# Optimization experiments

Hardware: AMD Instinct MI355X
Metric: run time of the kernel (lower is better)

The kernel has to match this reference:

```python
import jax, jax.numpy as jnp
from jax import lax

D_MODEL = 1024
BATCH = 8
SEQ = 2048
DEPTH = 2
DEC_BATCH = 32
DEC_SEQ = 64
PAST_LEN = 2048

CHUNK = 64
N_MIXERS = 2
N_GLA_LAYERS = (DEPTH + 1) // 2
N_FOX_LAYERS = DEPTH // 2

GLA_HEADS = 4
GLA_DK = D_MODEL // 2 // GLA_HEADS
GLA_DV = D_MODEL // GLA_HEADS
GLA_HK = GLA_HEADS * GLA_DK
GLA_HV = GLA_HEADS * GLA_DV
GLA_GATE_RANK = 16
GLA_GATE_TAU = 16.0
GLA_IN = 2 * GLA_HK + 2 * GLA_HV + GLA_GATE_RANK

FOX_HEADS = 16
FOX_HD = D_MODEL // FOX_HEADS
FOX_HW = FOX_HEADS * FOX_HD
FOX_IN = 3 * FOX_HW + FOX_HEADS
FOX_QBLOCK = 128
FOX_FORGET_BIAS_INIT = 3.0

D_FF = -(-8 * D_MODEL // (3 * 256)) * 256
EPS = 1e-6
MASK_VALUE = -1e30


def rmsnorm(x, g):
    xf = x.astype(jnp.float32)
    y = xf * lax.rsqrt(jnp.mean(xf * xf, axis=-1, keepdims=True) + EPS)
    return (y * g.astype(jnp.float32)).astype(x.dtype)


def swiglu(h, w_in, w_down):
    gu = h @ w_in
    gate, up = jnp.split(gu, [D_FF], axis=-1)
    return (jax.nn.silu(gate) * up) @ w_down


def gla_recurrence(q, k, v, g, s0):
    B, T = q.shape[:2]
    n = -(-T // CHUNK)
    pad = n * CHUNK - T

    def pad_t(a):
        return jnp.pad(a, ((0, 0), (0, pad), (0, 0), (0, 0)))

    def to_blocks(a):
        return a.reshape(B, n, CHUNK, a.shape[2], a.shape[3]).transpose(1, 0, 3, 2, 4)

    qc = to_blocks(pad_t(q)).astype(jnp.float32)
    kc = to_blocks(pad_t(k)).astype(jnp.float32)
    vc = to_blocks(pad_t(v)).astype(jnp.float32)
    gc = to_blocks(pad_t(g)).astype(jnp.float32)
    b = jnp.cumsum(gc, axis=3)
    b_last = b[:, :, :, -1:, :]
    qe = qc * jnp.exp(b) * (GLA_DK ** -0.5)
    ke = kc * jnp.exp(-b)
    kd = kc * jnp.exp(b_last - b)
    causal = jnp.tril(jnp.ones((CHUNK, CHUNK), dtype=bool))
    a = jnp.where(causal, jnp.einsum('nbhtd,nbhsd->nbhts', qe, ke), 0.0)
    o_intra = jnp.einsum('nbhts,nbhsv->nbhtv', a, vc)

    def step(s, xs):
        qe_c, kd_c, v_c, dec_c = xs
        o = jnp.einsum('bhtd,bhdv->bhtv', qe_c, s)
        s = s * dec_c[..., None] + jnp.einsum('bhsd,bhsv->bhdv', kd_c, v_c)
        return s, o

    s_fin, o_inter = lax.scan(step, s0.astype(jnp.float32),
                              (qe, kd, vc, jnp.exp(b_last[:, :, :, 0, :])))
    o = (o_intra + o_inter).transpose(1, 0, 3, 2, 4).reshape(B, n * CHUNK, GLA_HEADS, GLA_DV)[:, :T]
    return o.astype(q.dtype), s_fin.astype(s0.dtype)


def gla_mixer(h, s0, w_in, w_g2, b_g, norm_g, w_out):
    B, T, _ = h.shape
    proj = h @ w_in
    q, k, v, r, gl = jnp.split(proj, [GLA_HK, 2 * GLA_HK, 2 * GLA_HK + GLA_HV, 2 * GLA_HK + 2 * GLA_HV], axis=-1)
    q = q.reshape(B, T, GLA_HEADS, GLA_DK)
    k = k.reshape(B, T, GLA_HEADS, GLA_DK)
    v = v.reshape(B, T, GLA_HEADS, GLA_DV)
    g = (jax.nn.log_sigmoid((gl @ w_g2 + b_g).astype(jnp.float32)) / GLA_GATE_TAU)
    g = g.reshape(B, T, GLA_HEADS, GLA_DK)
    o, s = gla_recurrence(q, k, v, g, s0)
    o = rmsnorm(o, norm_g.reshape(GLA_HEADS, GLA_DV)).reshape(B, T, GLA_HV)
    return (o * jax.nn.silu(r)) @ w_out, s


def fox_attend(q, k, v, c_q, c_k, q_pos, k_pos):
    s = jnp.einsum('bqhd,bkhd->bhqk', q, k).astype(jnp.float32) * (FOX_HD ** -0.5)
    bias = c_q.transpose(0, 2, 1)[:, :, :, None] - c_k.transpose(0, 2, 1)[:, :, None, :]
    mask = k_pos[None, :] <= q_pos[:, None]
    p = jax.nn.softmax(jnp.where(mask, s + bias, MASK_VALUE), axis=-1)
    return jnp.einsum('bhqk,bkhd->bqhd', p.astype(v.dtype), v)


def fox_project(h, w_in, b_f):
    B, T, _ = h.shape
    proj = h @ w_in
    q, k, v, fl = jnp.split(proj, [FOX_HW, 2 * FOX_HW, 3 * FOX_HW], axis=-1)
    q = q.reshape(B, T, FOX_HEADS, FOX_HD)
    k = k.reshape(B, T, FOX_HEADS, FOX_HD)
    v = v.reshape(B, T, FOX_HEADS, FOX_HD)
    logf = jax.nn.log_sigmoid((fl + b_f).astype(jnp.float32))
    return q, k, v, logf


def fox_mixer_prompt(h, w_in, b_f, w_out):
    B, T, _ = h.shape
    q, k, v, logf = fox_project(h, w_in, b_f)
    c = jnp.cumsum(logf, axis=1)
    nb = T // FOX_QBLOCK
    qb = q.reshape(B, nb, FOX_QBLOCK, FOX_HEADS, FOX_HD).transpose(1, 0, 2, 3, 4)
    cb = c.reshape(B, nb, FOX_QBLOCK, FOX_HEADS).transpose(1, 0, 2, 3)
    pos = jnp.arange(T, dtype=jnp.int32)
    pb = pos.reshape(nb, FOX_QBLOCK)
    o = lax.map(lambda xs: fox_attend(xs[0], k, v, xs[1], c, xs[2], pos), (qb, cb, pb))
    o = o.transpose(1, 0, 2, 3, 4).reshape(B, T, FOX_HW)
    return o @ w_out, k, v, logf.astype(h.dtype)


def fox_mixer_sample(h, k_cache, v_cache, logf_cache, w_in, b_f, w_out):
    B, S, _ = h.shape
    P = k_cache.shape[1]
    q, k, v, logf = fox_project(h, w_in, b_f)
    k_all = jnp.concatenate([k_cache.astype(k.dtype), k], axis=1)
    v_all = jnp.concatenate([v_cache.astype(v.dtype), v], axis=1)
    c = jnp.cumsum(jnp.concatenate([logf_cache.astype(jnp.float32), logf], axis=1), axis=1)
    k_pos = jnp.arange(P + S, dtype=jnp.int32)
    q_pos = P + jnp.arange(S, dtype=jnp.int32)
    o = fox_attend(q, k_all, v_all, c[:, P:], c, q_pos, k_pos).reshape(B, S, FOX_HW)
    return o @ w_out, k, v, logf.astype(h.dtype)


def setup_inputs(seed: int = 0) -> dict:
    key = jax.random.key(seed)
    ks = jax.random.split(key, 24)
    nrm = lambda k, shape, scale: jax.random.normal(k, shape, jnp.float32) * scale
    return {
        "x_prompt": nrm(ks[0], (BATCH, SEQ, D_MODEL), 1.0),
        "x_sample": nrm(ks[1], (DEC_BATCH, DEC_SEQ, D_MODEL), 1.0),
        "state_gla": nrm(ks[2], (N_GLA_LAYERS, DEC_BATCH, GLA_HEADS, GLA_DK, GLA_DV), 0.5),
        "cache_fox_k": nrm(ks[3], (N_FOX_LAYERS, DEC_BATCH, PAST_LEN, FOX_HEADS, FOX_HD), 1.0),
        "cache_fox_v": nrm(ks[4], (N_FOX_LAYERS, DEC_BATCH, PAST_LEN, FOX_HEADS, FOX_HD), 1.0),
        "cache_fox_logf": jax.nn.log_sigmoid(FOX_FORGET_BIAS_INIT + nrm(ks[5], (N_FOX_LAYERS, DEC_BATCH, PAST_LEN, FOX_HEADS), 1.0)),
        "norm_mix": 1.0 + nrm(ks[6], (DEPTH, D_MODEL), 0.02),
        "gla_w_in": nrm(ks[7], (N_GLA_LAYERS, D_MODEL, GLA_IN), D_MODEL ** -0.5),
        "gla_w_g2": nrm(ks[8], (N_GLA_LAYERS, GLA_GATE_RANK, GLA_HK), GLA_GATE_RANK ** -0.5),
        "gla_b_g": nrm(ks[9], (N_GLA_LAYERS, GLA_HK), 0.1),
        "gla_norm": 1.0 + nrm(ks[10], (N_GLA_LAYERS, GLA_HV), 0.02),
        "gla_w_out": nrm(ks[11], (N_GLA_LAYERS, GLA_HV, D_MODEL), GLA_HV ** -0.5),
        "fox_w_in": nrm(ks[12], (N_FOX_LAYERS, D_MODEL, FOX_IN), D_MODEL ** -0.5),
        "fox_b_f": FOX_FORGET_BIAS_INIT + nrm(ks[13], (N_FOX_LAYERS, FOX_HEADS), 0.1),
        "fox_w_out": nrm(ks[14], (N_FOX_LAYERS, FOX_HW, D_MODEL), FOX_HW ** -0.5),
        "norm_ffn": 1.0 + nrm(ks[15], (DEPTH, D_MODEL), 0.02),
        "ffn_w_in": nrm(ks[16], (DEPTH, D_MODEL, 2 * D_FF), D_MODEL ** -0.5),
        "ffn_w_down": nrm(ks[17], (DEPTH, D_FF, D_MODEL), D_FF ** -0.5),
        "norm_final": 1.0 + nrm(ks[18], (D_MODEL,), 0.02),
    }


def reference(x_prompt, x_sample, state_gla, cache_fox_k, cache_fox_v, cache_fox_logf,
              norm_mix, gla_w_in, gla_w_g2, gla_b_g, gla_norm, gla_w_out,
              fox_w_in, fox_b_f, fox_w_out, norm_ffn, ffn_w_in, ffn_w_down, norm_final):
    xp, xs = x_prompt, x_sample
    gla_sp, gla_ss = [], []
    fox_kp, fox_vp, fox_fp, fox_ks, fox_vs, fox_fs = [], [], [], [], [], []
    for i in range(DEPTH):
        j = i // N_MIXERS
        hp = rmsnorm(xp, norm_mix[i])
        hs = rmsnorm(xs, norm_mix[i])
        if i % N_MIXERS == 0:
            s0 = jnp.zeros((xp.shape[0], GLA_HEADS, GLA_DK, GLA_DV), xp.dtype)
            op, sp = gla_mixer(hp, s0, gla_w_in[j], gla_w_g2[j], gla_b_g[j], gla_norm[j], gla_w_out[j])
            os_, ss = gla_mixer(hs, state_gla[j], gla_w_in[j], gla_w_g2[j], gla_b_g[j], gla_norm[j], gla_w_out[j])
            gla_sp.append(sp)
            gla_ss.append(ss)
        else:
            op, kp, vp, fp = fox_mixer_prompt(hp, fox_w_in[j], fox_b_f[j], fox_w_out[j])
            os_, ks_, vs_, fs_ = fox_mixer_sample(hs, cache_fox_k[j], cache_fox_v[j], cache_fox_logf[j],
                                                 fox_w_in[j], fox_b_f[j], fox_w_out[j])
            fox_kp.append(kp); fox_vp.append(vp); fox_fp.append(fp)
            fox_ks.append(ks_); fox_vs.append(vs_); fox_fs.append(fs_)
        xp = xp + op
        xs = xs + os_
        xp = xp + swiglu(rmsnorm(xp, norm_ffn[i]), ffn_w_in[i], ffn_w_down[i])
        xs = xs + swiglu(rmsnorm(xs, norm_ffn[i]), ffn_w_in[i], ffn_w_down[i])
    y_prompt = rmsnorm(xp, norm_final)
    y_sample = rmsnorm(xs, norm_final)
    gla_state_p = jnp.stack(gla_sp, axis=0)
    gla_state_s = jnp.stack(gla_ss, axis=0)
    fox_k_p = jnp.stack(fox_kp, axis=0)
    fox_v_p = jnp.stack(fox_vp, axis=0)
    fox_logf_p = jnp.stack(fox_fp, axis=0)
    fox_k_s = jnp.stack(fox_ks, axis=0)
    fox_v_s = jnp.stack(fox_vs, axis=0)
    fox_logf_s = jnp.stack(fox_fs, axis=0)
    return (y_prompt, y_sample, gla_state_p, fox_k_p, fox_v_p, fox_logf_p,
            gla_state_s, fox_k_s, fox_v_s, fox_logf_s)
```

## Files before the change

kernel.hip:

```cpp
#include <hip/hip_runtime.h>
#include <hip/hip_cooperative_groups.h>
#include <cstdio>
#include <cstdint>
#include <cmath>
namespace cg = cooperative_groups;
#define MK_MULTI 0
namespace pg8 {
#define PG8_LAS __attribute__((address_space(3)))
typedef unsigned short bf16_t;
typedef short bf16x8 __attribute__((ext_vector_type(8)));
typedef float f32x4 __attribute__((ext_vector_type(4)));
typedef unsigned u32x4 __attribute__((ext_vector_type(4)));
constexpr int BM = 256, BK = 64, HALF = 128, HTB = HALF * BK * 2  , STAGE_BYTES = 8 * HTB, NXCD = 8, WGM = 8;

__host__ __device__ __forceinline__ int lds_byte(int r, int c) { const int st = (r >> 4) * 2 + (c >> 5), rr = r & 15, cc = c & 31, ob = rr * 64 + cc * 2; return st * 1024 + (ob ^ (((ob >> 9) & 1) << 5)); }
__host__ __device__ __forceinline__ void stage_rc(int b, int& R, int& C) { const int st = b / 1024, sb = b % 1024, swz = sb ^ (((sb >> 9) & 1) << 5); R = (st >> 1) * 16 + swz / 64; C = (st & 1) * 32 + (swz % 64) / 2; }
__host__ __device__ __forceinline__ int perm32(int rho) { const int n = rho >> 4, i = rho & 15; return 8 * (i >> 2) + 4 * n + (i & 3); }

struct Unit { int pm, pn; };
struct Gemm { const bf16_t* A; const bf16_t* Bt; int M, N, K; };

struct StaticOrder {
    int nM, nN, nwg, G, c;
    __host__ __device__ void init(int M, int N, int G_, int c_) { nM = M / BM; nN = N / BM; nwg = nM * nN; G = G_; c = c_; }
// ... 352 lines not shown
    }
};
struct EpiResid {
    static constexpr bool PERM = true, AFTER_DRAIN = false;
    const float* xin_p; const float* xin_s; float* xout; bf16_t* xb; float* ssout;
    __device__ __forceinline__ void operator()(const pg8::f32x4 (&acc)[2][2][4][2], const pg8::Unit& u, int wr, int wc, int fr, int fq) const {
        const int row0 = u.pm * 256 + wr * 64 + fr;
#pragma unroll
        for (int ai = 0; ai < 2; ++ai)
#pragma unroll
            for (int m = 0; m < 4; ++m) {
                const int row = row0 + ai * 128 + m * 16;
                const float* xi = (row < MP) ? xin_p + (size_t)row * DM : xin_s + (size_t)(row - MP) * DM;
                float sq = 0.f;
#pragma unroll
                for (int bj = 0; bj < 2; ++bj) { const int col = u.pn * 256 + bj * 128 + wc * 32 + 8 * fq;
                    const f32x4 a0 = *(const f32x4*)(xi + col) + acc[ai][bj][m][0], a1 = *(const f32x4*)(xi + col + 4) + acc[ai][bj][m][1];
                    *(f32x4*)(xout + (size_t)row * DM + col) = a0; *(f32x4*)(xout + (size_t)row * DM + col + 4) = a1;
                    u32x4 w; w.x = pk(a0[0], a0[1]); w.y = pk(a0[2], a0[3]); w.z = pk(a1[0], a1[1]); w.w = pk(a1[2], a1[3]);
                    *(u32x4*)(xb + (size_t)row * DM + col) = w;
                    sq += dot4(a0) + dot4(a1); }
                sq += __shfl_xor(sq, 16); sq += __shfl_xor(sq, 32);
                if (fq == 0) atomicAdd(ssout + row, sq);
            }
    }
};
struct EpiSwiglu {
    static constexpr bool PERM = true, AFTER_DRAIN = false;
    const float* ss; bf16_t* act;
    __device__ __forceinline__ void operator()(const pg8::f32x4 (&acc)[2][2][4][2], const pg8::Unit& u, int wr, int wc, int fr, int fq) const {
        const int row0 = u.pm * 256 + wr * 64 + fr;
#pragma unroll
        for (int ai = 0; ai < 2; ++ai)
#pragma unroll
            for (int m = 0; m < 4; ++m) {
                const int row = row0 + ai * 128 + m * 16; const float rs = rsqrtf(ss[row] * (1.f / DM) + EPS);
                float y[8];
#pragma unroll
                for (int n = 0; n < 2; ++n)
#pragma unroll
                    for (int i = 0; i < 4; ++i) { const float g = acc[ai][0][m][n][i] * rs, up = acc[ai][1][m][n][i] * rs; y[4 * n + i] = g * up * __builtin_amdgcn_rcpf(1.f + __expf(-g)); }
                u32x4 w; w.x = pk(y[0], y[1]); w.y = pk(y[2], y[3]); w.z = pk(y[4], y[5]); w.w = pk(y[6], y[7]);
                *(u32x4*)(act + (size_t)row * DFF + u.pn * 128 + wc * 32 + 8 * fq) = w;
            }
    }
};
struct EpiFoxProj {
    static constexpr bool PERM = true, AFTER_DRAIN = false;
    const float* ss; bf16_t* qkv; float* out; const float* bf;
    __device__ __forceinline__ void operator()(const pg8::f32x4 (&acc)[2][2][4][2], const pg8::Unit& u, int wr, int wc, int fr, int fq) const {
        const int row0 = u.pm * 256 + wr * 64 + fr;
        const int sect = u.pn >> 2;
#pragma unroll
        for (int ai = 0; ai < 2; ++ai)
#pragma unroll
            for (int m = 0; m < 4; ++m) {
                const int row = row0 + ai * 128 + m * 16; const float rs = rsqrtf(ss[row] * (1.f / DM) + EPS);
                if (u.pn < 12) {
                    const float sc = (sect == 0) ? rs * QSCALE2 : rs;
                    float* fdst = nullptr;
                    if (sect == 1) fdst = (row < MP) ? out + O_FKP + (size_t)row * DM : out + O_FKS + (size_t)(row - MP) * DM;
                    if (sect == 2) fdst = (row < MP) ? out + O_FVP + (size_t)row * DM : out + O_FVS + (size_t)(row - MP) * DM;
#pragma unroll
                    for (int bj = 0; bj < 2; ++bj) { const f32x4 v0 = acc[ai][bj][m][0] * sc, v1 = acc[ai][bj][m][1] * sc;
                        u32x4 w; w.x = pk(v0[0], v0[1]); w.y = pk(v0[2], v0[3]); w.z = pk(v1[0], v1[1]); w.w = pk(v1[2], v1[3]);
                        const int cl = bj * 128 + wc * 32 + 8 * fq;
                        *(u32x4*)(qkv + (size_t)row * NPJ + u.pn * 256 + cl) = w;
                        if (sect > 0) { float* d = fdst + (u.pn & 3) * 256 + cl; *(f32x4*)d = v0; *(f32x4*)(d + 4) = v1; } }
                } else if (wc == 0 && fq < 2) {
                    float* d = (row < MP) ? out + O_FLP + (size_t)row * 16 : out + O_FLS + (size_t)(row - MP) * 16;
#pragma unroll
                    for (int n = 0; n < 2; ++n) { const f32x4 v = acc[ai][0][m][n] * rs; f32x4 o;
#pragma unroll
                        for (int i = 0; i < 4; ++i) o[i] = log_sigmoid(v[i] + bf[8 * fq + 4 * n + i]);
                        *(f32x4*)(d + 8 * fq + 4 * n) = o; }
                }
            }
    }
};

constexpr int GL_OFF = 0, GSUM_OFF = 4096, DECS_OFF = 6144, QE_OFF = 8192, KE_OFF = 25600, VT_OFF = 43008, AL_OFF = 79872, KDT_OFF = 8192, OL_OFF = 8192;
constexpr int QES = 136, VTS = 72, OLS = 260;

template <int MODE> __device__ __forceinline__ void gla_item(const Args& a, LAS unsigned char* lds, int cid, int h) {
    const int tid = threadIdx.x, lane = tid & 63, w = tid >> 6, l31 = lane & 31, hi = lane >> 5;
    const int row0 = cid * 64;
    const bool prompt = cid < 256;
    LAS float* GLs = (LAS float*)(lds + GL_OFF); LAS float* GSUM = (LAS float*)(lds + GSUM_OFF); LAS float* DECS = (LAS float*)(lds + DECS_OFF);
    LAS bf16_t* QE = (LAS bf16_t*)(lds + QE_OFF); LAS bf16_t* KE = (LAS bf16_t*)(lds + KE_OFF); LAS bf16_t* VT = (LAS bf16_t*)(lds + VT_OFF);
    LAS bf16_t* AL = (LAS bf16_t*)(lds + AL_OFF); LAS bf16_t* KDT = (LAS bf16_t*)(lds + KDT_OFF);
    const bf16_t* P = (const bf16_t*)(a.ws + WS_PROJ) + (size_t)row0 * NPJ;
    const float* GL = (const float*)(a.ws + WS_GL);
    const float* state = a.in[I_STATE];

    bf16x8 sfr[8];
    if (MODE == 1) {
        if (prompt) {
            const bf16_t* sp = (const bf16_t*)(a.ws + WS_SPREV) + ((size_t)(cid * 4 + h) * 256 + 32 * w + l31) * 128 + 8 * hi;
#pragma unroll
            for (int ks = 0; ks < 8; ++ks) sfr[ks] = *(const bf16x8*)(sp + 16 * ks);
        } else {
            const float* s0 = state + ((size_t)((cid - 256) * 4 + h) * 128) * 256 + 32 * w + l31;
#pragma unroll
            for (int ks = 0; ks < 8; ++ks) { float f[8];
#pragma unroll
                for (int j = 0; j < 8; ++j) f[j] = s0[(size_t)(16 * ks + 8 * hi + j) * 256];
                u32x4 o; o.x = pk(f[0], f[1]); o.y = pk(f[2], f[3]); o.z = pk(f[4], f[5]); o.w = pk(f[6], f[7]); sfr[ks] = __builtin_bit_cast(bf16x8, o); }
        }
    }
    unsigned kraw[16], qraw[16];
    {
        const int dk_ = tid & 127, tg_ = tid >> 7;
        const bf16_t* kp_ = P + (size_t)(16 * tg_) * NPJ + 512 + h * 128 + dk_;
#pragma unroll
        for (int i = 0; i < 16; ++i) kraw[i] = kp_[(size_t)i * NPJ];
        if (MODE == 1) { const bf16_t* qp_ = P + (size_t)(16 * tg_) * NPJ + h * 128 + dk_;
#pragma unroll
            for (int i = 0; i < 16; ++i) qraw[i] = qp_[(size_t)i * NPJ]; }
    }
    float wv[16];
#pragma unroll
    for (int j = 0; j < 16; ++j) wv[j] = a.in[I_GWG2][j * 512 + h * 128 + (tid & 127)];
    const float bias = a.in[I_GBG][h * 128 + (tid & 127)];
    if (tid < 256) ((LAS f32x4*)GLs)[tid] = *(const f32x4*)(GL + (size_t)(row0 + (tid >> 2)) * 16 + (tid & 3) * 4);
    {
        const int dvv = tid & 255, th = tid >> 8; const bf16_t* vp = P + (size_t)(32 * th) * NPJ + 1024 + h * 256 + dvv;
#pragma unroll
        for (int q4 = 0; q4 < 4; ++q4) { unsigned e[8];
#pragma unroll
            for (int i = 0; i < 8; ++i) e[i] = vp[(size_t)(8 * q4 + i) * NPJ];
            u32x4 o; o.x = e[0] | (e[1] << 16); o.y = e[2] | (e[3] << 16); o.z = e[4] | (e[5] << 16); o.w = e[6] | (e[7] << 16);
            *(LAS u32x4*)(VT + dvv * VTS + 32 * th + 8 * q4) = o; }
    }
    __syncthreads();
    const int dk = tid & 127, tg = tid >> 7;
    float bc[16];
    {
        float run = 0.f;
#pragma unroll
        for (int i = 0; i < 16; ++i) { const LAS f32x4* gp = (const LAS f32x4*)(GLs + (16 * tg + i) * 16); float z = bias;
#pragma unroll
            for (int j4 = 0; j4 < 4; ++j4) { const f32x4 gq = gp[j4]; z += gq[0] * wv[4 * j4] + gq[1] * wv[4 * j4 + 1] + gq[2] * wv[4 * j4 + 2] + gq[3] * wv[4 * j4 + 3]; }
            run += log_sigmoid(z) * (1.f / 16.f); bc[i] = run; }
        GSUM[tg * 128 + dk] = run;
    }
    __syncthreads();
    float off = 0.f, blast = 0.f;
#pragma unroll
    for (int g = 0; g < 4; ++g) { const float s = GSUM[g * 128 + dk]; blast += s; if (g < tg) off += s; }
    if (MODE == 0) {
        float kd[16];
#pragma unroll
        for (int i = 0; i < 16; ++i) { const float b = bc[i] + off; kd[i] = bf2f(kraw[i]) * __expf(blast - b); }
        u32x4 o0, o1; o0.x = pk(kd[0], kd[1]); o0.y = pk(kd[2], kd[3]); o0.z = pk(kd[4], kd[5]); o0.w = pk(kd[6], kd[7]);
        o1.x = pk(kd[8], kd[9]); o1.y = pk(kd[10], kd[11]); o1.z = pk(kd[12], kd[13]); o1.w = pk(kd[14], kd[15]);
        *(LAS u32x4*)(KDT + dk * VTS + 16 * tg) = o0; *(LAS u32x4*)(KDT + dk * VTS + 16 * tg + 8) = o1;
        if (tg == 0) { const float d = __expf(blast); DECS[dk] = d; if (prompt) ((float*)(a.ws + WS_DEC))[(size_t)(cid * 4 + h) * 128 + dk] = d; }
    } else {
#pragma unroll
        for (int i = 0; i < 16; ++i) { const float b = bc[i] + off; const int t = 16 * tg + i;
            const float qe = bf2f(qraw[i]) * __expf(b) * 0.08838834764831845f, ke = bf2f(kraw[i]) * __expf(-b);
            QE[t * QES + dk] = (bf16_t)f2bf(qe); KE[t * QES + dk] = (bf16_t)f2bf(ke); }
    }
    __syncthreads();
    if (MODE == 0) {
        bf16x8 vf[4];
#pragma unroll
        for (int ks = 0; ks < 4; ++ks) vf[ks] = *(const LAS bf16x8*)(VT + (32 * w + l31) * VTS + 16 * ks + 8 * hi);
        f32x16 acc[4];
#pragma unroll
        for (int d = 0; d < 4; ++d) acc[d] = f32x16{};
#pragma unroll
        for (int d = 0; d < 4; ++d)
#pragma unroll
            for (int ks = 0; ks < 4; ++ks) { const bf16x8 kf = *(const LAS bf16x8*)(KDT + (32 * d + l31) * VTS + 16 * ks + 8 * hi);
                acc[d] = prompt ? MFMA32(vf[ks], kf, acc[d]) : MFMA32(kf, vf[ks], acc[d]); }
        if (prompt) {
            bf16_t* dst = (bf16_t*)(a.ws + WS_DST) + ((size_t)(cid * 4 + h) * 256 + 32 * w) * 128;
#pragma unroll
            for (int d = 0; d < 4; ++d)
#pragma unroll
                for (int r = 0; r < 16; ++r) dst[(size_t)crow(r, hi) * 128 + 32 * d + l31] = (bf16_t)f2bf(acc[d][r]);
        } else {
            const size_t base = ((size_t)((cid - 256) * 4 + h) * 128) * 256;
            float* outs = a.out + O_GSS;
#pragma unroll
            for (int d = 0; d < 4; ++d)
#pragma unroll
                for (int r = 0; r < 16; ++r) { const int dkk = 32 * d + crow(r, hi); const size_t idx = base + (size_t)dkk * 256 + 32 * w + l31; outs[idx] = state[idx] * DECS[dkk] + acc[d][r]; }
        }
    } else {
        u32x2 rraw[8];
#pragma unroll
        for (int i = 0; i < 8; ++i) rraw[i] = *(const u32x2*)(P + (size_t)(8 * w + i) * NPJ + 2048 + h * 256 + 4 * lane);
        f32x16 o[2]; o[0] = f32x16{}; o[1] = f32x16{};
#pragma unroll
        for (int tb = 0; tb < 2; ++tb)
#pragma unroll
            for (int ks = 0; ks < 8; ++ks) { const bf16x8 qa = *(const LAS bf16x8*)(QE + (32 * tb + l31) * QES + 16 * ks + 8 * hi); o[tb] = MFMA32(qa, sfr[ks], o[tb]); }
        if (w < 3) {
            const int tb = (w > 0) ? 1 : 0, sb = (w == 2) ? 1 : 0;
            f32x16 am = f32x16{};
#pragma unroll
            for (int ks = 0; ks < 8; ++ks) { const bf16x8 qa = *(const LAS bf16x8*)(QE + (32 * tb + l31) * QES + 16 * ks + 8 * hi), kb = *(const LAS bf16x8*)(KE + (32 * sb + l31) * QES + 16 * ks + 8 * hi);
                am = MFMA32(qa, kb, am); }
#pragma unroll
            for (int r = 0; r < 16; ++r) { const int tl = crow(r, hi); float v = am[r]; if (tb == sb && l31 > tl) v = 0.f; AL[(32 * tb + tl) * VTS + 32 * sb + l31] = (bf16_t)f2bf(v); }
        }
        __syncthreads();
#pragma unroll
        for (int tb = 0; tb < 2; ++tb)
#pragma unroll
            for (int ks = 0; ks < 4; ++ks) { if (tb == 0 && ks >= 2) continue;
                const bf16x8 aa = *(const LAS bf16x8*)(AL + (32 * tb + l31) * VTS + 16 * ks + 8 * hi), vb = *(const LAS bf16x8*)(VT + (32 * w + l31) * VTS + 16 * ks + 8 * hi);
                o[tb] = MFMA32(aa, vb, o[tb]); }
        __syncthreads();
// ... 216 lines not shown
    pload_a(R0, a, b, h, NT - 1, cbase, tid); pload_a(R1, a, b, h, NT - 2, cbase, tid); pload_a(R2, a, b, h, NT - 3, cbase, tid);
    WAIT_P(8, R0); pstore(R0, lds, tid);
    pload_a(R0, a, b, h, NT - 4, cbase, tid);
    __syncthreads();
    float mrun = -INFINITY, lrun = 0.f;
    f32x16 ot[2]; ot[0] = f32x16{}; ot[1] = f32x16{};
#define PSTEP(tt, RR) do { if ((tt) < NT) { const int ti_ = NT - 1 - (tt); if (64 * ti_ <= qmax_w) attn_tile<false>(lds + ((tt) & 1) * AT_BUF, qf, nullptr, cq2, qpos, 64 * ti_, ti_ >= 4 * qb, mrun, lrun, ot, l31, hi); \
        { WAIT_P(8, RR); pstore(RR, lds + (((tt) + 1) & 1) * AT_BUF, tid); pload_a(RR, a, b, h, (NT - 5 - (tt)) > 0 ? NT - 5 - (tt) : 0, cbase, tid); } \
        __syncthreads(); } } while (0)
#pragma unroll 1
    for (int t = 0; t < NT; t += 3) { PSTEP(t, R1); PSTEP(t + 1, R2); PSTEP(t + 2, R0); }
#undef PSTEP
    WAIT_P(0, R0); WAIT_P(0, R1); WAIT_P(0, R2);
    lrun += __shfl_xor(lrun, 32);
    const float inv = 1.f / lrun;
    bf16_t* og = (bf16_t*)(a.ws + WS_OG) + qrow * DM + h * 64;
#pragma unroll
    for (int db = 0; db < 2; ++db)
#pragma unroll
        for (int j = 0; j < 4; ++j) { u32x2 o; o.x = pk(ot[db][4 * j] * inv, ot[db][4 * j + 1] * inv); o.y = pk(ot[db][4 * j + 2] * inv, ot[db][4 * j + 3] * inv);
            *(u32x2*)(og + 32 * db + 8 * j + 4 * hi) = o; }
}

struct TileRegs2 { u32x4 k[4], v[4]; float ck; };
__device__ __forceinline__ void sload2(TileRegs2& R, const Args& a, int b, int h, int t, const float* cbase, int st) {
#pragma unroll
    for (int q = 0; q < 2; ++q) {
        const int item = st + 256 * q, kvl = item >> 3, ch = item & 7, kp = item >> 4, c4 = item & 15;
        if (t < 32) {
            const float* kptr = a.in[I_CK] + (((size_t)b * 2048 + 64 * t + kvl) * 16 + h) * 64 + 8 * ch;
            R.k[2 * q] = *(const u32x4*)kptr; R.k[2 * q + 1] = *(const u32x4*)(kptr + 4);
            const float* vptr = a.in[I_CV] + (((size_t)b * 2048 + 64 * t + 2 * kp) * 16 + h) * 64 + 4 * c4;
            R.v[2 * q] = *(const u32x4*)vptr; R.v[2 * q + 1] = *(const u32x4*)(vptr + 1024);
        } else {
            const size_t rowbase = (size_t)(MP + b * 64);
            const bf16_t* qkv = (const bf16_t*)(a.ws + WS_PROJ);
            R.k[2 * q] = *(const u32x4*)(qkv + (rowbase + kvl) * NPJ + 1024 + h * 64 + 8 * ch);
            const bf16_t* vptr = qkv + (rowbase + 2 * kp) * NPJ + 2048 + h * 64 + 4 * c4;
            const u32x2 x0 = *(const u32x2*)vptr, x1 = *(const u32x2*)(vptr + NPJ);
            R.v[2 * q].x = x0.x; R.v[2 * q].y = x0.y; R.v[2 * q + 1].x = x1.x; R.v[2 * q + 1].y = x1.y;
        }
    }
    R.ck = cbase[64 * t + (st & 63)];
}
__device__ __forceinline__ void sload2a(TileRegs2& R, const Args& a, int b, int h, int t, const float* cbase, int st) {
#pragma unroll
    for (int q = 0; q < 2; ++q) {
        const int item = st + 256 * q, kvl = item >> 3, ch = item & 7, kp = item >> 4, c4 = item & 15;
        const float* kptr = a.in[I_CK] + (((size_t)b * 2048 + 64 * t + kvl) * 16 + h) * 64 + 8 * ch;
        gld16(R.k[2 * q], kptr); gld16(R.k[2 * q + 1], kptr + 4);
        const float* vptr = a.in[I_CV] + (((size_t)b * 2048 + 64 * t + 2 * kp) * 16 + h) * 64 + 4 * c4;
        gld16(R.v[2 * q], vptr); gld16(R.v[2 * q + 1], vptr + 1024);
    }
    gld4(R.ck, cbase + 64 * t + (st & 63));
}
#define WAIT_R2(N, R) asm volatile("s_waitcnt vmcnt(" #N ")" : "+v"(R.k[0]), "+v"(R.k[1]), "+v"(R.k[2]), "+v"(R.k[3]), "+v"(R.v[0]), "+v"(R.v[1]), "+v"(R.v[2]), "+v"(R.v[3]), "+v"(R.ck))
__device__ __forceinline__ void sstore2(const TileRegs2& R, LAS unsigned char* buf, bool f32src, int st) {
    LAS unsigned* VT32 = (LAS unsigned*)(buf + AT_VOFF);
#pragma unroll
    for (int q = 0; q < 2; ++q) {
        const int item = st + 256 * q, kvl = item >> 3, ch = item & 7, kp = item >> 4, c4 = item & 15;
        if (f32src) {
            const u32x4 k0 = R.k[2 * q], k1 = R.k[2 * q + 1];
            u32x4 o; o.x = pk(__uint_as_float(k0.x), __uint_as_float(k0.y)); o.y = pk(__uint_as_float(k0.z), __uint_as_float(k0.w));
            o.z = pk(__uint_as_float(k1.x), __uint_as_float(k1.y)); o.w = pk(__uint_as_float(k1.z), __uint_as_float(k1.w));
            *(LAS u32x4*)(buf + (kvl * AT_KS + 8 * ch) * 2) = o;
#pragma unroll
            for (int i = 0; i < 4; ++i) VT32[(4 * c4 + i) * (AT_VS / 2) + kp] = pk(__uint_as_float(R.v[2 * q][i]), __uint_as_float(R.v[2 * q + 1][i]));
        } else {
            *(LAS u32x4*)(buf + (kvl * AT_KS + 8 * ch) * 2) = R.k[2 * q];
            const u32x4 v0 = R.v[2 * q], v1 = R.v[2 * q + 1];
            VT32[(4 * c4 + 0) * (AT_VS / 2) + kp] = (v0.x & 0xffffu) | (v1.x << 16);
            VT32[(4 * c4 + 1) * (AT_VS / 2) + kp] = (v0.x >> 16) | (v1.x & 0xffff0000u);
            VT32[(4 * c4 + 2) * (AT_VS / 2) + kp] = (v0.y & 0xffffu) | (v1.y << 16);
            VT32[(4 * c4 + 3) * (AT_VS / 2) + kp] = (v0.y >> 16) | (v1.y & 0xffff0000u);
        }
    }
    if (st < 64) { const float c = -R.ck * LOG2E; const unsigned h1 = f2bf(c); const float r1 = c - bf2f(h1); const unsigned h2 = f2bf(r1); const unsigned h3 = f2bf(r1 - bf2f(h2));
        u32x2 o; o.x = h1 | (h2 << 16); o.y = h3; ((LAS u32x2*)(buf + AT_COFF))[st] = o; }
}
__device__ __forceinline__ void attn_unit_sample(const Args& a, LAS unsigned char* lds, int b, int h) {
    int tid_ = threadIdx.x; asm volatile("" : "+v"(tid_));
    const int tid = tid_, lane = tid & 63, w = __builtin_amdgcn_readfirstlane(tid >> 6), l31 = lane & 31, hi = lane >> 5;
    const bool active = w < 2, stager = (w >= 2 && w < 6);
    const int st = tid - 128;
    const int qpos = 2048 + 32 * (w & 1) + l31;
    const size_t qrow = (size_t)(MP + b * 64 + 32 * (w & 1) + l31);
    const float* cbase = (const float*)(a.ws + WS_CS) + (size_t)(b * 16 + h) * 2112;
    const bf16_t* qkv = (const bf16_t*)(a.ws + WS_PROJ);
    bf16x8 qf[4];
#pragma unroll
    for (int ks = 0; ks < 4; ++ks) qf[ks] = *(const bf16x8*)(qkv + qrow * NPJ + h * 64 + 16 * ks + 8 * hi);
    const float cq2 = cbase[qpos] * LOG2E;
    TileRegs2 R0, R1, R2;
    if (stager) { sload2(R0, a, b, h, 32, cbase, st); sload2a(R1, a, b, h, 31, cbase, st); sload2a(R2, a, b, h, 30, cbase, st);
        sstore2(R0, lds, false, st);
        sload2a(R0, a, b, h, 29, cbase, st); }
    __syncthreads();
    float mrun = -INFINITY, lrun = 0.f;
    f32x16 ot[2]; ot[0] = f32x16{}; ot[1] = f32x16{};
#define SSTEP(tt, RR) do { if (active) attn_tile<false>(lds + ((tt) & 1) * AT_BUF, qf, nullptr, cq2, qpos, 64 * (32 - (tt)), (tt) == 0, mrun, lrun, ot, l31, hi); \
        if (stager) { WAIT_R2(18, RR); sstore2(RR, lds + (((tt) + 1) & 1) * AT_BUF, true, st); sload2a(RR, a, b, h, (28 - (tt)) > 0 ? 28 - (tt) : 0, cbase, st); } \
        __syncthreads(); } while (0)
#pragma unroll 1
    for (int t = 0; t < 33; t += 3) { SSTEP(t, R1); SSTEP(t + 1, R2); SSTEP(t + 2, R0); }
#undef SSTEP
    if (stager) { WAIT_R2(0, R0); WAIT_R2(0, R1); WAIT_R2(0, R2); }
    if (active) {
        lrun += __shfl_xor(lrun, 32);
        const float inv = 1.f / lrun;
        bf16_t* og = (bf16_t*)(a.ws + WS_OG) + qrow * DM + h * 64;
#pragma unroll
        for (int db = 0; db < 2; ++db)
#pragma unroll
            for (int j = 0; j < 4; ++j) { u32x2 o; o.x = pk(ot[db][4 * j] * inv, ot[db][4 * j + 1] * inv); o.y = pk(ot[db][4 * j + 2] * inv, ot[db][4 * j + 3] * inv);
                *(u32x2*)(og + 32 * db + 8 * j + 4 * hi) = o; }
    }
}

__device__ __forceinline__ void fox_attention(const Args& a, LAS unsigned char* lds, int vcu, int G) {
#pragma unroll 1
    for (int pass = 0; pass < 2; ++pass) {
        if ((pass ^ (vcu & 1)) == 0) {
#ifdef ATT_DUP_PROMPT
          for (int rep2_ = 0; rep2_ < 2; ++rep2_)
#endif
            if (G == 256) {
                const int bh = vcu >> 1, s0 = 2 * (vcu & 1);
#pragma unroll 1
                for (int i = 0; i < 4; ++i) attn_unit_prompt(a, lds, bh >> 4, bh & 15, (i & 1) ? s0 + (i >> 1) : 7 - s0 - (i >> 1));
            } else {
#pragma unroll 1
                for (int u = vcu; u < 1024; u += G) attn_unit_prompt(a, lds, (u & 127) >> 4, u & 15, 7 - (u >> 7));
            }
        } else {
#pragma unroll 1
            for (int u = vcu; u < 512; u += G) attn_unit_sample(a, lds, u >> 4, u & 15);
        }
    }
}

#ifndef PH_MASK
#define PH_MASK 0x7fff
#endif
#define IN(k) (((PH_MASK >> (k)) & 1) && a.ph_lo <= (k) && (k) < a.ph_hi)
#define SEAM(k) do { if (IN(k) && IN((k) + 1)) { if ((k) == 0) cg::this_grid().sync(); else xcd_barrier(xbar); } } while (0)
#ifndef DUP_MASK
#define DUP_MASK 0
#endif
#define REP(k) _Pragma("unroll 1") for (int rep_ = 0; rep_ < ((((DUP_MASK) >> (k)) & 1) ? 2 : 1); ++rep_)
#define REPSYNC(k) do { if ((((DUP_MASK) >> (k)) & 1)) xcd_barrier(xbar); } while (0)
template <int L> __device__ __forceinline__ void common_gemms(const Args& a, LAS unsigned char* lds, int G, int bx, const XcdBarrier& xbar) {
    unsigned char* ws = a.ws;
    float* SS = (float*)(ws + WS_SS);
    bf16_t* XB = (bf16_t*)(ws + WS_XB); float* XR = (float*)(ws + WS_XR); bf16_t* OG = (bf16_t*)(ws + WS_OG); bf16_t* ACT = (bf16_t*)(ws + WS_ACT);
    constexpr int po = L ? 11 : 5;
    if (IN(po)) { pg8::Gemm g{OG, (const bf16_t*)(ws + (L ? WS_WFOUT : WS_WGOUT)), MT, DM, DM}; pg8::StaticOrder S; S.init(MT, DM, G, bx);
        EpiResid E{L ? XR : a.in[I_XP], L ? XR + (size_t)MP * DM : a.in[I_XS], XR, XB, SS + (L ? 3 : 1) * 32768};
        pg8::gemm_phase<EpiResid, pg8::StaticOrder, true, true>(lds, g, S, E);
        if (L == 0 && G == 256 && !MK_MULTI && bx >= 32) convert_weights(a, lds, 1, (bx - 32) * 8 + (int)(threadIdx.x >> 6), 224 * 8); }
    SEAM(po);
    if (IN(po + 1)) REP(po + 1) { pg8::Gemm g{XB, (const bf16_t*)(ws + WS_WFFI + (size_t)L * 11 * MiB), MT, 2 * DFF, DM}; pg8::StaticOrder S; S.init(MT, 2 * DFF, G, bx);
        EpiSwiglu E{SS + (L ? 3 : 1) * 32768, ACT}; pg8::gemm_phase<EpiSwiglu, pg8::StaticOrder, true, true>(lds, g, S, E); REPSYNC(po + 1); }
    SEAM(po + 1);
    if (IN(po + 2)) { pg8::Gemm g{ACT, (const bf16_t*)(ws + WS_WFFD + (size_t)L * 6 * MiB), MT, DM, DFF}; pg8::StaticOrder S; S.init(MT, DM, G, bx);
        EpiResid E{XR, XR + (size_t)MP * DM, XR, XB, SS + (L ? 4 : 2) * 32768};
        pg8::gemm_phase<EpiResid, pg8::StaticOrder, true, true>(lds, g, S, E); }
    SEAM(po + 2);
}
constexpr int NPH = 15;
__global__ void __launch_bounds__(512, 2) fwd(Args a) {
    extern __shared__ __attribute__((aligned(16))) unsigned char lds_raw[];
    LAS unsigned char* lds = (LAS unsigned char*)lds_raw;
    const int G = gridDim.x, bx = blockIdx.x;
    const int vcu = (G % 8 == 0) ? (bx % 8) * (G / 8) + bx / 8 : bx;
    unsigned char* ws = a.ws;
    float* SS = (float*)(ws + WS_SS);
    bf16_t* XB = (bf16_t*)(ws + WS_XB); bf16_t* PROJ = (bf16_t*)(ws + WS_PROJ);

    volatile LAS unsigned* MISC = (volatile LAS unsigned*)(lds + 131072);
    if (threadIdx.x < 64) MISC[threadIdx.x] = 0u;
    __syncthreads();
    XcdBarrier xbar; xbar.bar = (unsigned*)ws; xbar.x = 0; xbar.st = nullptr;
    if (a.ph_hi - a.ph_lo > 1) xbar = xcd_barrier_post((unsigned*)ws, MISC + 8);
    if (IN(0)) REP(0) { p0_prologue(a, lds, vcu, G); REPSYNC(0); }
    SEAM(0);
    if (IN(1)) { pg8::Gemm g{XB, (const bf16_t*)(ws + WS_WGIN), MT, NPROJ, DM}; pg8::StaticOrder S; S.init(MT, NPROJ, G, bx);
        EpiGlaProj E{SS, PROJ, (float*)(ws + WS_GL)}; pg8::gemm_phase<EpiGlaProj, pg8::StaticOrder, true, true>(lds, g, S, E); }
    SEAM(1);
    if (IN(2)) REP(2) {
#pragma unroll 1
        for (int it = vcu; it < 1152; it += G) gla_item<0>(a, lds, it >> 2, it & 3);
        REPSYNC(2); }
    SEAM(2);
    if (IN(3)) REP(3) { gla_scan(a, vcu, G); REPSYNC(3); }
    SEAM(3);
    if (IN(4)) REP(4) {
#pragma unroll 1
        for (int it = vcu; it < 1152; it += G) gla_item<1>(a, lds, it >> 2, it & 3);
        REPSYNC(4); }
    SEAM(4);
    common_gemms<0>(a, lds, G, bx, xbar);
    if (IN(8)) { pg8::Gemm g{XB, (const bf16_t*)(ws + WS_WFIN), MT, NPROJ, DM}; pg8::StaticOrder S; S.init(MT, NPROJ, G, bx);
        EpiFoxProj E{SS + 2 * 32768, PROJ, a.out, a.in[I_FBF]}; pg8::gemm_phase<EpiFoxProj, pg8::StaticOrder, true, true>(lds, g, S, E); }
    SEAM(8);
    if (IN(9)) REP(9) { fox_cumsum(a, lds, vcu, G); REPSYNC(9); }
    SEAM(9);
    if (IN(10)) REP(10) { fox_attention(a, lds, vcu, G); REPSYNC(10); }
    SEAM(10);
    common_gemms<1>(a, lds, G, bx, xbar);
#ifdef EXTRA_SYNCS
    for (int i_ = 0; i_ < EXTRA_SYNCS; ++i_) xcd_barrier(xbar);
#endif
    if (IN(14)) p_final(a, vcu, G);
#undef IN
#undef SEAM
}

extern "C" void kernel_launch(void* const* d_in, const int* in_sizes, int n_in, void* d_out, int out_size, void* d_ws, size_t ws_size, hipStream_t stream) {
    static int grid = 0;
    if (grid == 0) {
        if (n_in != 19 || ws_size < WS_END || out_size != 62160896) { fprintf(stderr, "kernel_launch: unexpected problem shape (n_in %d, out %d, ws %zu)\n", n_in, out_size, ws_size); grid = -1; return; }
        if (hipFuncSetAttribute((const void*)fwd, hipFuncAttributeMaxDynamicSharedMemorySize, LDS_BYTES) != hipSuccess) { fprintf(stderr, "kernel_launch: hipFuncSetAttribute failed\n"); grid = -1; return; }
        int dev = 0, cus = 0, per_cu = 0;
        (void)hipGetDevice(&dev); (void)hipDeviceGetAttribute(&cus, hipDeviceAttributeMultiprocessorCount, dev);
        (void)hipOccupancyMaxActiveBlocksPerMultiprocessor(&per_cu, (const void*)fwd, 512, LDS_BYTES);
        (void)hipGetLastError();
        if (per_cu < 1) per_cu = 1;
        grid = cus * 1;
        if (grid <= 0) grid = 256;
    }
    if (grid < 0) return;
    (void)hipMemsetAsync((char*)d_ws + WS_CTL, 0, CTL_BYTES, stream);
    Args a{};
    for (int i = 0; i < 19; ++i) a.in[i] = (const float*)d_in[i];
    a.out = (float*)d_out; a.ws = (unsigned char*)d_ws;
#if MK_MULTI
    for (int ph = 0; ph < NPH; ++ph) { a.ph_lo = ph; a.ph_hi = ph + 1; hipLaunchKernelGGL(fwd, dim3(grid), dim3(512), LDS_BYTES, stream, a); }
#else
    a.ph_lo = 0; a.ph_hi = NPH;
    void* args[] = {&a};
    hipError_t e = hipLaunchCooperativeKernel((const void*)fwd, dim3(grid), dim3(512), args, LDS_BYTES, stream);
    if (e != hipSuccess) fprintf(stderr, "kernel_launch: cooperative launch failed: %s (grid %d)\n", hipGetErrorString(e), grid);
#endif
}
```

Measured before the change: 1.761 ms.

## Prefetch next GLA item into registers and deepen sample-attention staging pipeline

The GLA per-chunk items now load the next item's V projection rows and gate logits into registers while the current item computes, instead of loading them at the start of each item. The sample-path FoX attention is restructured so stager waves run a 4-deep register prefetch ring in their own loop, separate from the compute waves' loop. Both changes aim to hide global-memory latency behind compute. The cost is higher register pressure, which may lower occupancy or cause spills. A debug duplicate-sample macro is also added.

```diff
diff --git a/kernel.hip b/kernel.hip
--- a/kernel.hip
+++ b/kernel.hip
@@ -458,7 +458,15 @@
 constexpr int GL_OFF = 0, GSUM_OFF = 4096, DECS_OFF = 6144, QE_OFF = 8192, KE_OFF = 25600, VT_OFF = 43008, AL_OFF = 79872, KDT_OFF = 8192, OL_OFF = 8192;
 constexpr int QES = 136, VTS = 72, OLS = 260;
 
-template <int MODE> __device__ __forceinline__ void gla_item(const Args& a, LAS unsigned char* lds, int cid, int h) {
+struct GlaPre { unsigned v[32]; f32x4 gl; };
+__device__ __forceinline__ void gla_prefetch(GlaPre& pf, const Args& a, int cid, int h) {
+    const int tid = threadIdx.x, dvv = tid & 255, th = tid >> 8, row0 = cid * 64;
+    const bf16_t* vp = (const bf16_t*)(a.ws + WS_PROJ) + (size_t)(row0 + 32 * th) * NPJ + 1024 + h * 256 + dvv;
+#pragma unroll
+    for (int i = 0; i < 32; ++i) pf.v[i] = vp[(size_t)i * NPJ];
+    pf.gl = *(const f32x4*)((const float*)(a.ws + WS_GL) + (size_t)(row0 + ((tid & 255) >> 2)) * 16 + (tid & 3) * 4);
+}
+template <int MODE> __device__ __forceinline__ void gla_item(const Args& a, LAS unsigned char* lds, int cid, int h, GlaPre& pf, int next) {
     const int tid = threadIdx.x, lane = tid & 63, w = tid >> 6, l31 = lane & 31, hi = lane >> 5;
     const int row0 = cid * 64;
     const bool prompt = cid < 256;
@@ -498,16 +506,15 @@
 #pragma unroll
     for (int j = 0; j < 16; ++j) wv[j] = a.in[I_GWG2][j * 512 + h * 128 + (tid & 127)];
     const float bias = a.in[I_GBG][h * 128 + (tid & 127)];
-    if (tid < 256) ((LAS f32x4*)GLs)[tid] = *(const f32x4*)(GL + (size_t)(row0 + (tid >> 2)) * 16 + (tid & 3) * 4);
+    if (tid < 256) ((LAS f32x4*)GLs)[tid] = pf.gl;
     {
-        const int dvv = tid & 255, th = tid >> 8; const bf16_t* vp = P + (size_t)(32 * th) * NPJ + 1024 + h * 256 + dvv;
-#pragma unroll
-        for (int q4 = 0; q4 < 4; ++q4) { unsigned e[8];
-#pragma unroll
-            for (int i = 0; i < 8; ++i) e[i] = vp[(size_t)(8 * q4 + i) * NPJ];
-            u32x4 o; o.x = e[0] | (e[1] << 16); o.y = e[2] | (e[3] << 16); o.z = e[4] | (e[5] << 16); o.w = e[6] | (e[7] << 16);
+        const int dvv = tid & 255, th = tid >> 8;
+#pragma unroll
+        for (int q4 = 0; q4 < 4; ++q4) { u32x4 o; o.x = pf.v[8 * q4] | (pf.v[8 * q4 + 1] << 16); o.y = pf.v[8 * q4 + 2] | (pf.v[8 * q4 + 3] << 16);
+            o.z = pf.v[8 * q4 + 4] | (pf.v[8 * q4 + 5] << 16); o.w = pf.v[8 * q4 + 6] | (pf.v[8 * q4 + 7] << 16);
             *(LAS u32x4*)(VT + dvv * VTS + 32 * th + 8 * q4) = o; }
     }
+    if (next >= 0) gla_prefetch(pf, a, next >> 2, next & 3);
     __syncthreads();
     const int dk = tid & 127, tg = tid >> 7;
     float bc[16];
@@ -890,39 +897,47 @@
 __device__ __forceinline__ void attn_unit_sample(const Args& a, LAS unsigned char* lds, int b, int h) {
     int tid_ = threadIdx.x; asm volatile("" : "+v"(tid_));
     const int tid = tid_, lane = tid & 63, w = __builtin_amdgcn_readfirstlane(tid >> 6), l31 = lane & 31, hi = lane >> 5;
-    const bool active = w < 2, stager = (w >= 2 && w < 6);
-    const int st = tid - 128;
-    const int qpos = 2048 + 32 * (w & 1) + l31;
-    const size_t qrow = (size_t)(MP + b * 64 + 32 * (w & 1) + l31);
     const float* cbase = (const float*)(a.ws + WS_CS) + (size_t)(b * 16 + h) * 2112;
-    const bf16_t* qkv = (const bf16_t*)(a.ws + WS_PROJ);
-    bf16x8 qf[4];
-#pragma unroll
-    for (int ks = 0; ks < 4; ++ks) qf[ks] = *(const bf16x8*)(qkv + qrow * NPJ + h * 64 + 16 * ks + 8 * hi);
-    const float cq2 = cbase[qpos] * LOG2E;
-    TileRegs2 R0, R1, R2;
-    if (stager) { sload2(R0, a, b, h, 32, cbase, st); sload2a(R1, a, b, h, 31, cbase, st); sload2a(R2, a, b, h, 30, cbase, st);
+    if (w >= 2 && w < 6) {
+        const int st = tid - 128;
+        TileRegs2 R0, R1, R2, R3;
+        sload2(R0, a, b, h, 32, cbase, st); sload2a(R1, a, b, h, 31, cbase, st); sload2a(R2, a, b, h, 30, cbase, st); sload2a(R3, a, b, h, 29, cbase, st);
         sstore2(R0, lds, false, st);
-        sload2a(R0, a, b, h, 29, cbase, st); }
-    __syncthreads();
-    float mrun = -INFINITY, lrun = 0.f;
-    f32x16 ot[2]; ot[0] = f32x16{}; ot[1] = f32x16{};
-#define SSTEP(tt, RR) do { if (active) attn_tile<false>(lds + ((tt) & 1) * AT_BUF, qf, nullptr, cq2, qpos, 64 * (32 - (tt)), (tt) == 0, mrun, lrun, ot, l31, hi); \
-        if (stager) { WAIT_R2(18, RR); sstore2(RR, lds + (((tt) + 1) & 1) * AT_BUF, true, st); sload2a(RR, a, b, h, (28 - (tt)) > 0 ? 28 - (tt) : 0, cbase, st); } \
-        __syncthreads(); } while (0)
+        sload2a(R0, a, b, h, 28, cbase, st);
+        __syncthreads();
+#define SSTEP(tt, RR) do { WAIT_R2(27, RR); sstore2(RR, lds + (((tt) + 1) & 1) * AT_BUF, true, st); sload2a(RR, a, b, h, (27 - (tt)) > 0 ? 27 - (tt) : 0, cbase, st); __syncthreads(); } while (0)
 #pragma unroll 1
-    for (int t = 0; t < 33; t += 3) { SSTEP(t, R1); SSTEP(t + 1, R2); SSTEP(t + 2, R0); }
+        for (int t = 0; t < 32; t += 4) { SSTEP(t, R1); SSTEP(t + 1, R2); SSTEP(t + 2, R3); SSTEP(t + 3, R0); }
+        SSTEP(32, R1);
 #undef SSTEP
-    if (stager) { WAIT_R2(0, R0); WAIT_R2(0, R1); WAIT_R2(0, R2); }
-    if (active) {
-        lrun += __shfl_xor(lrun, 32);
-        const float inv = 1.f / lrun;
-        bf16_t* og = (bf16_t*)(a.ws + WS_OG) + qrow * DM + h * 64;
-#pragma unroll
-        for (int db = 0; db < 2; ++db)
-#pragma unroll
-            for (int j = 0; j < 4; ++j) { u32x2 o; o.x = pk(ot[db][4 * j] * inv, ot[db][4 * j + 1] * inv); o.y = pk(ot[db][4 * j + 2] * inv, ot[db][4 * j + 3] * inv);
-                *(u32x2*)(og + 32 * db + 8 * j + 4 * hi) = o; }
+        WAIT_R2(0, R0); WAIT_R2(0, R1); WAIT_R2(0, R2); WAIT_R2(0, R3);
+    } else {
+        const bool active = w < 2;
+        const int qpos = 2048 + 32 * (w & 1) + l31;
+        const size_t qrow = (size_t)(MP + b * 64 + 32 * (w & 1) + l31);
+        const bf16_t* qkv = (const bf16_t*)(a.ws + WS_PROJ);
+        bf16x8 qf[4];
+#pragma unroll
+        for (int ks = 0; ks < 4; ++ks) qf[ks] = *(const bf16x8*)(qkv + qrow * NPJ + h * 64 + 16 * ks + 8 * hi);
+        const float cq2 = cbase[qpos] * LOG2E;
+        float mrun = -INFINITY, lrun = 0.f;
+        f32x16 ot[2]; ot[0] = f32x16{}; ot[1] = f32x16{};
+        __syncthreads();
+#pragma unroll 1
+        for (int tt = 0; tt < 33; ++tt) {
+            if (active) attn_tile<false>(lds + (tt & 1) * AT_BUF, qf, nullptr, cq2, qpos, 64 * (32 - tt), tt == 0, mrun, lrun, ot, l31, hi);
+            __syncthreads();
+        }
+        if (active) {
+            lrun += __shfl_xor(lrun, 32);
+            const float inv = 1.f / lrun;
+            bf16_t* og = (bf16_t*)(a.ws + WS_OG) + qrow * DM + h * 64;
+#pragma unroll
+            for (int db = 0; db < 2; ++db)
+#pragma unroll
+                for (int j = 0; j < 4; ++j) { u32x2 o; o.x = pk(ot[db][4 * j] * inv, ot[db][4 * j + 1] * inv); o.y = pk(ot[db][4 * j + 2] * inv, ot[db][4 * j + 3] * inv);
+                    *(u32x2*)(og + 32 * db + 8 * j + 4 * hi) = o; }
+        }
     }
 }
 
@@ -942,6 +957,9 @@
                 for (int u = vcu; u < 1024; u += G) attn_unit_prompt(a, lds, (u & 127) >> 4, u & 15, 7 - (u >> 7));
             }
         } else {
+#ifdef ATT_DUP_SAMPLE
+            for (int rep3_ = 0; rep3_ < 2; ++rep3_)
+#endif
 #pragma unroll 1
             for (int u = vcu; u < 512; u += G) attn_unit_sample(a, lds, u >> 4, u & 15);
         }
@@ -997,15 +1015,17 @@
         EpiGlaProj E{SS, PROJ, (float*)(ws + WS_GL)}; pg8::gemm_phase<EpiGlaProj, pg8::StaticOrder, true, true>(lds, g, S, E); }
     SEAM(1);
     if (IN(2)) REP(2) {
+        { GlaPre pf; if (vcu < 1152) gla_prefetch(pf, a, vcu >> 2, vcu & 3);
 #pragma unroll 1
-        for (int it = vcu; it < 1152; it += G) gla_item<0>(a, lds, it >> 2, it & 3);
+        for (int it = vcu; it < 1152; it += G) gla_item<0>(a, lds, it >> 2, it & 3, pf, (it + G < 1152) ? it + G : -1); }
         REPSYNC(2); }
     SEAM(2);
     if (IN(3)) REP(3) { gla_scan(a, vcu, G); REPSYNC(3); }
     SEAM(3);
     if (IN(4)) REP(4) {
+        { GlaPre pf; if (vcu < 1152) gla_prefetch(pf, a, vcu >> 2, vcu & 3);
 #pragma unroll 1
-        for (int it = vcu; it < 1152; it += G) gla_item<1>(a, lds, it >> 2, it & 3);
+        for (int it = vcu; it < 1152; it += G) gla_item<1>(a, lds, it >> 2, it & 3, pf, (it + G < 1152) ? it + G : -1); }
         REPSYNC(4); }
     SEAM(4);
     common_gemms<0>(a, lds, G, bx, xbar);
```

After: 1.743 ms. No clear change (-1.0%).
